# Performance work log

Hardware: AMD Instinct MI355X
Metric: run time of the kernel (lower is better)

The kernel has to match this reference:

```python
import math
import jax
import jax.numpy as jnp
from jax import lax

D_MODEL = 1024
BATCH = 8
SEQ = 4096
DEPTH = 4

MEM_LEN = 256
MAX_POS_OFFSET = 4096

DN_HEADS = 4
DN_HEAD_DIM = 128
DN_KEY_DIM = DN_HEADS * DN_HEAD_DIM
DN_QKV_DIM = 3 * DN_KEY_DIM
DN_CONV = 4
DN_CHUNK = 64

SW_HEADS = 8
SW_HEAD_DIM = 64
SW_DIM = SW_HEADS * SW_HEAD_DIM
SW_BRANCHES = ((128, 1), (512, 4), (2048, 16))
SW_BLOCK = 128
ROPE_THETA = 10000.0

IN_SPLITS = (DN_QKV_DIM, DN_KEY_DIM, DN_HEADS, DN_HEADS, SW_DIM, SW_DIM, SW_DIM)
HYB_IN = sum(IN_SPLITS)
HYB_MIX = DN_KEY_DIM + SW_DIM

S5_GROUP = 16
S5_GROUPS = D_MODEL // S5_GROUP
S5_STATE = 64

X_HEADS = 4
X_HEAD_DIM = D_MODEL // X_HEADS

FFN_HIDDEN = -(-8 * D_MODEL // (3 * 256)) * 256

N_EVEN = (DEPTH + 1) // 2
N_ODD = DEPTH // 2
DEEPNORM_ALPHA = (2 * DEPTH) ** 0.25
DEEPNORM_BETA = (8 * DEPTH) ** -0.25
LN_EPS = 1e-5
RMS_EPS = 1e-6


def _split_points(sizes):
    pts, acc = [], 0
    for s in sizes[:-1]:
        acc += s
        pts.append(acc)
    return pts


def layer_norm(x, g, b):
    xf = x.astype(jnp.float32)
    mu = xf.mean(-1, keepdims=True)
    var = jnp.square(xf - mu).mean(-1, keepdims=True)
    return (xf - mu) * lax.rsqrt(var + LN_EPS) * g.astype(jnp.float32) + b.astype(jnp.float32)


def post_norm(h, sub, g, b):
    return layer_norm(DEEPNORM_ALPHA * h.astype(jnp.float32) + sub.astype(jnp.float32), g, b).astype(h.dtype)


def rms_norm(x, g):
    xf = x.astype(jnp.float32)
    return xf * lax.rsqrt(jnp.mean(xf * xf, -1, keepdims=True) + RMS_EPS) * g.astype(jnp.float32)


def l2_normalize(x):
    xf = x.astype(jnp.float32)
    return xf * lax.rsqrt(jnp.sum(xf * xf, -1, keepdims=True) + RMS_EPS)


def causal_depthwise_conv(x, w):
    k, c = w.shape
    return lax.conv_general_dilated(
        x, w.astype(x.dtype)[:, None, :], window_strides=(1,), padding=[(k - 1, 0)],
        dimension_numbers=('NWC', 'WIO', 'NWC'), feature_group_count=c)


def rope(x, pos):
    d = x.shape[-1]
    inv_freq = ROPE_THETA ** (-jnp.arange(0, d, 2, dtype=jnp.float32) / d)
    ang = pos.astype(jnp.float32)[..., None] * inv_freq
    cos, sin = jnp.cos(ang)[:, :, None, :], jnp.sin(ang)[:, :, None, :]
    xf = x.astype(jnp.float32)
    x1, x2 = xf[..., : d // 2], xf[..., d // 2:]
    return jnp.concatenate([x1 * cos - x2 * sin, x2 * cos + x1 * sin], -1).astype(x.dtype)


def gated_delta_rule(q, k, v, g, beta):
    bsz, s, h, dk = q.shape
    dv = v.shape[-1]
    c = DN_CHUNK
    n = s // c

    def chunk(t):
        return t.reshape(bsz, n, c, h, -1).transpose(0, 3, 1, 2, 4)

    q = chunk(q) * (dk ** -0.5)
    k = chunk(k)
    v = chunk(v)
    g = jnp.cumsum(chunk(g[..., None])[..., 0], axis=-1)
    beta = chunk(beta[..., None])[..., 0]
    causal = jnp.tril(jnp.ones((c, c), dtype=bool))
    strict = jnp.tril(jnp.ones((c, c), dtype=bool), -1)
    decay = jnp.exp(jnp.where(causal, g[..., :, None] - g[..., None, :], -jnp.inf))
    k_beta = k * beta[..., None]
    lower = jnp.where(strict, jnp.einsum('bhnid,bhnjd->bhnij', k_beta, k), 0.0) * decay
    eye = jnp.eye(c, dtype=jnp.float32)
    rhs = jnp.concatenate([v * beta[..., None], k_beta * jnp.exp(g)[..., None]], axis=-1)
    sol = lax.linalg.triangular_solve(lower + eye, rhs, left_side=True, lower=True,
                                      unit_diagonal=True)
    u, w = sol[..., :dv], sol[..., dv:]
    intra = jnp.einsum('bhnid,bhnjd->bhnij', q, k) * decay
    q_dec = q * jnp.exp(g)[..., None]
    g_last = g[..., -1]
    k_dec = k * jnp.exp(g_last[..., None] - g)[..., None]

    def step(state, inp):
        q_c, w_c, u_c, k_c, a_c, gl = inp
        v_new = u_c - jnp.einsum('bhcd,bhde->bhce', w_c, state)
        out = (jnp.einsum('bhcd,bhde->bhce', q_c, state)
               + jnp.einsum('bhij,bhje->bhie', a_c, v_new))
        state = state * jnp.exp(gl)[..., None, None] + jnp.einsum('bhcd,bhce->bhde', k_c, v_new)
        return state, out

    xs = tuple(jnp.moveaxis(t, 2, 0) for t in (q_dec, w, u, k_dec, intra, g_last))
    state0 = jnp.zeros((bsz, h, dk, dv), jnp.float32)
    _, out = lax.scan(step, state0, xs)
    return out.transpose(1, 0, 3, 2, 4).reshape(bsz, s, h, dv)


def gated_deltanet(qkv, z, b_logit, a_logit, conv_w, a_log, dt_bias, norm_g):
    bsz, s, _ = qkv.shape
    qkv = jax.nn.silu(causal_depthwise_conv(qkv, conv_w))
    q, k, v = jnp.split(qkv, [DN_KEY_DIM, 2 * DN_KEY_DIM], axis=-1)
    heads = lambda t: t.reshape(bsz, s, DN_HEADS, DN_HEAD_DIM)
    q = l2_normalize(heads(q))
    k = l2_normalize(heads(k))
    v = heads(v).astype(jnp.float32)
    beta = jax.nn.sigmoid(b_logit.astype(jnp.float32))
    g = -jnp.exp(a_log.astype(jnp.float32)) * jax.nn.softplus(
        a_logit.astype(jnp.float32) + dt_bias.astype(jnp.float32))
    o = gated_delta_rule(q, k, v, g, beta)
    o = rms_norm(o, norm_g) * jax.nn.silu(heads(z).astype(jnp.float32))
    return o.reshape(bsz, s, DN_KEY_DIM)


def dilated_branch(q, k, v, window, dilation):
    bsz, s, h, d = q.shape
    steps = window // dilation
    span = dilation * SW_BLOCK
    s_pad = -(-s // span) * span
    length = s_pad // dilation
    nb = length // SW_BLOCK

    def to_blocks(t):
        t = jnp.pad(t, ((0, 0), (0, s_pad - s), (0, 0), (0, 0)))
        t = t.reshape(bsz, length, dilation, h, -1).transpose(0, 2, 1, 3, 4)
        return t.reshape(bsz, dilation, nb, SW_BLOCK, h, -1)

    def with_prev(t):
        prev = jnp.pad(t, ((0, 0), (0, 0), (1, 0), (0, 0), (0, 0), (0, 0)))[:, :, :-1]
        return jnp.concatenate([prev, t], axis=3)

    def from_blocks(t):
        t = t.reshape(bsz, dilation, length, h, -1).transpose(0, 2, 1, 3, 4)
        return t.reshape(bsz, s_pad, h, -1)[:, :s]

    qb = to_blocks(q)
    kw = with_prev(to_blocks(k))
    vw = with_prev(to_blocks(v))
    scores = jnp.einsum('brnqhd,brnkhd->brnhqk', qb, kw,
                        preferred_element_type=jnp.float32) * (d ** -0.5)
    qi = jnp.arange(SW_BLOCK)[:, None] + SW_BLOCK
    kj = jnp.arange(2 * SW_BLOCK)[None, :]
    dist = qi - kj
    blk = jnp.arange(nb)[:, None, None]
    valid = (dist >= 0) & (dist <= steps) & (blk * SW_BLOCK + kj - SW_BLOCK >= 0)
    scores = jnp.where(valid[None, None, :, None], scores, -jnp.inf)
    m = scores.max(-1, keepdims=True)
    p = jnp.exp(scores - m)
    l = p.sum(-1)
    o = jnp.einsum('brnhqk,brnkhd->brnqhd', p, vw.astype(jnp.float32))
    o = o / jnp.swapaxes(l, -1, -2)[..., None]
    lse = jnp.swapaxes(m[..., 0] + jnp.log(l), -1, -2)
    return from_blocks(o), from_blocks(lse[..., None])[..., 0]


def dilated_attention(q, k, v, pos):
    q = rope(q, pos)
    k = rope(k, pos)
    outs, lses = [], []
    for window, dilation in SW_BRANCHES:
        o, lse = dilated_branch(q, k, v, window, dilation)
        outs.append(o)
        lses.append(lse)
    wts = jax.nn.softmax(jnp.stack(lses), axis=0)[..., None]
    return jnp.sum(jnp.stack(outs) * wts, axis=0)


def delta_dilated_mixer(h, positions, w_in, conv_w, a_log, dt_bias, norm_g, w_out):
    bsz, s, _ = h.shape
    proj = h @ w_in
    dn_qkv, dn_z, dn_b, dn_a, sw_q, sw_k, sw_v = jnp.split(proj, _split_points(IN_SPLITS), axis=-1)
    a_out = gated_deltanet(dn_qkv, dn_z, dn_b, dn_a, conv_w, a_log, dt_bias, norm_g)
    heads = lambda t: t.reshape(bsz, s, SW_HEADS, SW_HEAD_DIM)
    b_out = dilated_attention(heads(sw_q), heads(sw_k), heads(sw_v), positions).reshape(bsz, s, SW_DIM)
    mixed = jnp.concatenate([a_out, b_out], axis=-1).astype(h.dtype)
    return mixed @ w_out


def _lin_rec_combine(e1, e2):
    a1, b1 = e1
    a2, b2 = e2
    return a1 * a2, a2 * b1 + b2


def s5_mixer(u, a_re, a_im, log_dt, b_re, b_im, c_re, c_im, d_skip, w_o, w_g):
    bsz, s, d = u.shape
    uf = u.astype(jnp.float32)
    ug = uf.reshape(bsz, s, S5_GROUPS, S5_GROUP)
    f32 = jnp.float32
    a = lax.complex(a_re.astype(f32), a_im.astype(f32))
    dt = jnp.exp(log_dt.astype(f32))[:, None]
    a_bar = jnp.exp(a * dt)
    b_bar = ((a_bar - 1.0) / a)[..., None] * lax.complex(b_re.astype(f32), b_im.astype(f32))
    bu = jnp.einsum('gph,bsgh->bsgp', b_bar, ug.astype(jnp.complex64))
    a_seq = jnp.broadcast_to(a_bar, (1, s) + a_bar.shape)
    _, states = lax.associative_scan(_lin_rec_combine, (a_seq, bu), axis=1)
    y = (jnp.einsum('ghp,bsgp->bsgh', c_re.astype(f32), states.real)
         - jnp.einsum('ghp,bsgp->bsgh', c_im.astype(f32), states.imag))
    y = y.reshape(bsz, s, d) + d_skip.astype(f32) * uf
    hid = jax.nn.gelu(y).astype(u.dtype)
    return (hid @ w_o) * jax.nn.sigmoid(hid @ w_g)


def memory_cross_attention(h, mem, wq, wk, wv, wo):
    bsz, s, _ = h.shape
    m = mem.shape[1]
    q = (h @ wq).reshape(bsz, s, X_HEADS, X_HEAD_DIM)
    k = (mem @ wk).reshape(bsz, m, X_HEADS, X_HEAD_DIM)
    v = (mem @ wv).reshape(bsz, m, X_HEADS, X_HEAD_DIM)
    scores = jnp.einsum('bqhd,bkhd->bhqk', q, k, preferred_element_type=jnp.float32) * (X_HEAD_DIM ** -0.5)
    p = jax.nn.softmax(scores, axis=-1)
    o = jnp.einsum('bhqk,bkhd->bqhd', p, v.astype(jnp.float32)).reshape(bsz, s, D_MODEL)
    return o.astype(h.dtype) @ wo


def swiglu(h, wg, wu, wd):
    return (jax.nn.silu(h @ wg) * (h @ wu)) @ wd


def setup_inputs(seed: int = 0) -> dict:
    key = jax.random.key(seed)
    keys = iter(jax.random.split(key, 48))
    f32 = jnp.float32

    def nrm(shape, scale):
        return jax.random.normal(next(keys), shape, f32) * scale

    def uni(shape, lo, hi):
        return jax.random.uniform(next(keys), shape, f32, lo, hi)

    def gain(shape):
        return 1.0 + nrm(shape, 0.02)
# ... rest of the reference not shown
```

## Files before the change

### kernel.hip

```cpp
#include <hip/hip_runtime.h>
#include <hip/hip_cooperative_groups.h>
#include <cstdio>
namespace cg = cooperative_groups;
#ifndef USE_XATTN_MFMA
#define USE_XATTN_MFMA 1
#endif
#ifndef USE_S5_GEMM
#define USE_S5_GEMM 1
#endif
#ifndef USE_DIL_MFMA
#define USE_DIL_MFMA 1
#endif

typedef unsigned short bf16_t;
using bf16x8 = __attribute__((ext_vector_type(8))) short;
using f32x4 = __attribute__((ext_vector_type(4))) float;
#define DI __device__ __forceinline__

constexpr int T_ = 32768, S_ = 4096;
constexpr size_t MiB = (size_t)1 << 20;
constexpr size_t SZ_SQ = (size_t)1024 * 1024, SZ_WIN = (size_t)3712 * 1024, SZ_GLU = (size_t)2048 * 1024,
                 SZ_GU = (size_t)5632 * 1024, SZ_WD = (size_t)1024 * 2816;
constexpr size_t SZ_COMMON = 4 * SZ_SQ + SZ_GU + SZ_WD;
constexpr size_t W_EVEN0 = 4 * SZ_COMMON;
// ... 19 lines not shown
constexpr size_t OFF_WB = OFF_HB;
constexpr size_t OFF_UB = OFF_HB + 32 * MiB;
constexpr size_t OFF_EG = OFF_KX;
constexpr size_t OFF_XQ = OFF_BIG;
constexpr size_t OFF_XO = OFF_BIG + 64 * MiB;
constexpr size_t OFF_ACT = OFF_BIG;
constexpr size_t OFF_HID = OFF_BIG;
constexpr size_t OFF_SIN = OFF_BIG + 64 * MiB;
constexpr size_t OFF_KTAB = OFF_BIG + 80 * MiB;
constexpr size_t OFF_ETAB = OFF_BIG + 82 * MiB;
constexpr size_t OFF_GTAB = OFF_BIG + 90 * MiB;
constexpr size_t OFF_AL = OFF_BIG + 98 * MiB;

struct Params {
  const float* x; const float* mem; const int* pos;
  const float* hyb_w_in; const float* dn_conv_w; const float* dn_a_log; const float* dn_dt_bias; const float* dn_norm_g; const float* hyb_w_out;
  const float* s5_a_re; const float* s5_a_im; const float* s5_log_dt; const float* s5_b_re; const float* s5_b_im; const float* s5_c_re; const float* s5_c_im;
  const float* s5_d; const float* s5_glu_wo; const float* s5_glu_wg;
  const float* ln_mix_g; const float* ln_mix_b;
  const float* xq_w; const float* xk_w; const float* xv_w; const float* xo_w; const float* ln_x_g; const float* ln_x_b;
  const float* ffn_wg; const float* ffn_wu; const float* ffn_wd; const float* ln_ffn_g; const float* ln_ffn_b;
  float* out; char* ws;
};

DI int TID() { int t = threadIdx.x; asm volatile("" : "+v"(t)); return t; }
DI int BID() { int t = blockIdx.x; asm volatile("" : "+s"(t)); return t; }
DI int GDIM() { int t = gridDim.x; asm volatile("" : "+s"(t)); return t; }
typedef float f32x2_t __attribute__((ext_vector_type(2)));
typedef __bf16 bf16x2_t __attribute__((ext_vector_type(2)));
DI bf16_t f2bf(float x) { return __builtin_bit_cast(bf16_t, (__bf16)x); }
DI float bf2f(bf16_t v) { return __uint_as_float(((unsigned)v) << 16); }
DI unsigned pack2(float a, float b) { f32x2_t v = {a, b}; return __builtin_bit_cast(unsigned, __builtin_convertvector(v, bf16x2_t)); }
using u32x4 = __attribute__((ext_vector_type(4))) unsigned;
using u32x2 = __attribute__((ext_vector_type(2))) unsigned;
DI bf16x8 pack8(f32x4 a, f32x4 b) {
  u32x4 t; t[0] = pack2(a[0], a[1]); t[1] = pack2(a[2], a[3]); t[2] = pack2(b[0], b[1]); t[3] = pack2(b[2], b[3]);
  return __builtin_bit_cast(bf16x8, t);
}
#define MFMA16(a, b, c) __builtin_amdgcn_mfma_f32_16x16x32_bf16((a), (b), (c), 0, 0, 0)
DI int kperm(int x) { return (x & ~31) | (((x >> 2) & 3) * 8 + ((x >> 4) & 1) * 4 + (x & 3)); }
DI float wave_sum(float v) { for (int o = 32; o > 0; o >>= 1) v += __shfl_xor(v, o); return v; }
DI float wave_max(float v) { for (int o = 32; o > 0; o >>= 1) v = fmaxf(v, __shfl_xor(v, o)); return v; }
DI float sigmoidf_(float x) { return __builtin_amdgcn_rcpf(1.f + __expf(-x)); }
DI float siluf_(float x) { return x * sigmoidf_(x); }
DI float softplusf_(float x) { return fmaxf(x, 0.f) + log1pf(__expf(-fabsf(x))); }
DI float gelu_tanh(float x) { float u = 0.7978845608028654f * (x + 0.044715f * x * x * x); return 0.5f * x * (1.f + tanhf(u)); }
// ... 228 lines not shown
        *(uint4*)(As + (lrow + 32 * i) * LDT + lkc) = ra0[i];
        *(uint4*)(Bs + (lrow + 32 * i) * LDT + lkc) = rb0[i];
      }
      __syncthreads();
    }
    epi(acc, m0 + wm * 64, n0 + wc * 64);
    if (!has_next) break;
    w = wnext; m0 = m1; n0 = n1;
  }
}

template <class F>
DI void for_tiles(int mtiles, int ntiles, F f) {
  const int xcd = BID() & 7, slot = BID() >> 3, nslot = GDIM() >> 3;
  const int per = (mtiles >> 3) * ntiles;
  for (int w = slot; w < per; w += nslot) {
    int mi = w / ntiles, ni = w - mi * ntiles;
    f((mi * 8 + xcd), ni);
  }
}

#define EPI_LOOP for (int mt = 0; mt < 4; ++mt) for (int nt = 0; nt < 4; ++nt) for (int r = 0; r < 4; ++r)

DI void epi_resid(const Params& p, f32x4 (&acc)[4][4], int rb, int cb) {
  const int lane = TID() & 63, l15 = lane & 15, quad = lane >> 4;
#pragma unroll
  for (int mt = 0; mt < 4; ++mt)
#pragma unroll
    for (int nt = 0; nt < 4; ++nt) {
      float4* ptr = (float4*)(p.out + (size_t)(rb + mt * 16 + l15) * 1024 + cb + nt * 16 + quad * 4);
      float4 h = *ptr;
      h.x = ALPHA * h.x + acc[mt][nt][0]; h.y = ALPHA * h.y + acc[mt][nt][1]; h.z = ALPHA * h.z + acc[mt][nt][2]; h.w = ALPHA * h.w + acc[mt][nt][3];
      *ptr = h;
    }
}
DI void epi_bf16(bf16_t* dst, int ld, f32x4 (&acc)[4][4], int rb, int cb) {
  const int lane = TID() & 63, l15 = lane & 15, quad = lane >> 4;
#pragma unroll
  for (int mt = 0; mt < 4; ++mt)
#pragma unroll
    for (int nt = 0; nt < 4; ++nt) {
      u32x2 v; v[0] = pack2(acc[mt][nt][0], acc[mt][nt][1]); v[1] = pack2(acc[mt][nt][2], acc[mt][nt][3]);
      *(u32x2*)(dst + (size_t)(rb + mt * 16 + l15) * ld + cb + nt * 16 + quad * 4) = v;
    }
}

struct PlainLoad {
  const bf16_t* base; int ld;
  DI uint4 operator()(int row, int ks, int kc) const { return *(const uint4*)((const char*)base + (unsigned)((row * ld + ks * 64 + kc) * 2)); }
};

DI void phase_proj(const Params& p, int i, bf16_t* smem) {
  const bf16_t* W = (const bf16_t*)(p.ws + OFF_W) + W_EVEN0 + (size_t)i * (SZ_WIN + SZ_SQ);
  PlainLoad al{(const bf16_t*)(p.ws + OFF_HB), 1024}, bl{W, 1024};
// ... 20 lines not shown
            o1[0] = pack2(x1[0] * c.x - x2[0] * sn.x, x1[1] * c.y - x2[1] * sn.y); o1[1] = pack2(x1[2] * c.z - x2[2] * sn.z, x1[3] * c.w - x2[3] * sn.w);
            o2[0] = pack2(x2[0] * c.x + x1[0] * sn.x, x2[1] * c.y + x1[1] * sn.y); o2[1] = pack2(x2[2] * c.z + x1[2] * sn.z, x2[3] * c.w + x1[3] * sn.w);
            *(u32x2*)(dst + (size_t)row * 512 + c0 + d) = o1;
            *(u32x2*)(dst + (size_t)row * 512 + c0 + d + 32) = o2;
          }
        }
      } else if (cb < 3584) epi_bf16(swv, 512, acc, rb, cb - 3072);
      else if (cb == 3584) {
        if (quad < 2) {
#pragma unroll
          for (int mt = 0; mt < 4; ++mt)
            *(float4*)(logit + (size_t)(rb + mt * 16 + l15) * 8 + quad * 4) = make_float4(acc[mt][0][0], acc[mt][0][1], acc[mt][0][2], acc[mt][0][3]);
        }
      }
    }, smem);
  }
}

DI void phase_dil_attn(const Params& p, int first, int nblk);

DI void phase_dn_prep(const Params& p, int i, char* smem) {
  bf16_t* qs = (bf16_t*)smem; bf16_t* ks = qs + 64 * 136; bf16_t* vs = ks + 64 * 136;
  float* Lm = (float*)(smem + 3 * 17408); float* beta = Lm + 64 * 68; float* gcum = beta + 64; float* egc = gcum + 64;
  const bf16_t* dnqkv = (const bf16_t*)(p.ws + OFF_DNQKV);
  const float* logit = (const float*)(p.ws + OFF_LOGIT);
  bf16_t* qd_g = (bf16_t*)(p.ws + OFF_QD); bf16_t* kd_g = (bf16_t*)(p.ws + OFF_KD); bf16_t* in_g = (bf16_t*)(p.ws + OFF_INTRA);
  bf16_t* w_g = (bf16_t*)(p.ws + OFF_WB); bf16_t* u_g = (bf16_t*)(p.ws + OFF_UB); float* eg_g = (float*)(p.ws + OFF_EG);
  const float* cw = p.dn_conv_w + (size_t)i * 4 * 1536;
  const int tid = TID(), wave = tid >> 6, lane = tid & 63, l15 = lane & 15, quad = lane >> 4;
  const float QS = 0.08838834764831845f;
  for (int item = BID(); item < 2048; item += GDIM()) {
    const int b = item >> 8, h = (item >> 6) & 3, n = item & 63;
    const int t0 = b * 4096 + n * 64, s0 = n * 64;
    const float A = __expf(p.dn_a_log[i * 4 + h]), dtb = p.dn_dt_bias[i * 4 + h];
    {
      float cw0[3][4], cw1[3][4], x0[3][4], x1[3][4];
#pragma unroll
      for (int which = 0; which < 3; ++which)
#pragma unroll
        for (int j = 0; j < 4; ++j) {
          const int col = which * 512 + h * 128 + lane * 2;
          cw0[which][j] = cw[j * 1536 + col]; cw1[which][j] = cw[j * 1536 + col + 1];
        }
      const int ilb = wave * 16;
#pragma unroll
      for (int which = 0; which < 3; ++which)
#pragma unroll
        for (int j = 0; j < 3; ++j) {
          const int sq = s0 + ilb - 3 + j;
          unsigned v = 0u;
// ... 83 lines not shown
      for (int k = 0; k < 32; ++k) {
        const int e = tid + 256 * k;
        const int ii = e >> 7, d = e & 127;
        qd_g[(size_t)item * 8192 + ii * 128 + kperm(d)] = f2bf(bf2f(qs[ii * 136 + d]) * QS * egc[ii]);
        const int d2 = e >> 6, i2 = e & 63;
        kd_g[(size_t)item * 8192 + d2 * 64 + kperm(i2)] = f2bf(bf2f(ks[i2 * 136 + d2]) * __expf(gl - gcum[i2]));
      }
      if (tid == 0) eg_g[item] = __expf(gl);
    }
    __syncthreads();
  }
}

DI bf16x8 ld2(const bf16_t* ptr) {
  u32x2 lo = *(const u32x2*)ptr, hi = *(const u32x2*)(ptr + 16);
  u32x4 t; t[0] = lo[0]; t[1] = lo[1]; t[2] = hi[0]; t[3] = hi[1];
  return __builtin_bit_cast(bf16x8, t);
}

DI void dn_chain_item(const Params& p, int item, bf16_t* smem) {
  const int tid = TID(), wave = tid >> 6, lane = tid & 63, l15 = lane & 15, quad = lane >> 4;
  const int bh = item >> 1, half = item & 1;
  const int e0 = half * 64 + wave * 16 + l15;
  const bf16_t* qd_g = (const bf16_t*)(p.ws + OFF_QD); const bf16_t* kd_g = (const bf16_t*)(p.ws + OFF_KD); const bf16_t* in_g = (const bf16_t*)(p.ws + OFF_INTRA);
  const bf16_t* w_g = (const bf16_t*)(p.ws + OFF_WB); bf16_t* u_g = (bf16_t*)(p.ws + OFF_UB); const float* eg_g = (const float*)(p.ws + OFF_EG);
  bf16_t* wl = smem; bf16_t* ql = wl + 64 * 136; bf16_t* kl = ql + 64 * 136; bf16_t* il = kl + 128 * 72; bf16_t* ul = il + 64 * 72;
  uint4 rw0, rw1, rw2, rw3, rq0, rq1, rq2, rq3, rk0, rk1, rk2, rk3, ri0, ri1, ru0, ru1;
#define CH_GLOAD(n_) do { const size_t ci_ = (size_t)bh * 64 + (n_); \
    const bf16_t* w_ = w_g + ci_ * 8192 + tid * 8; const bf16_t* q_ = qd_g + ci_ * 8192 + tid * 8; const bf16_t* k_ = kd_g + ci_ * 8192 + tid * 8; \
    rw0 = *(const uint4*)(w_); rw1 = *(const uint4*)(w_ + 2048); rw2 = *(const uint4*)(w_ + 4096); rw3 = *(const uint4*)(w_ + 6144); \
    rq0 = *(const uint4*)(q_); rq1 = *(const uint4*)(q_ + 2048); rq2 = *(const uint4*)(q_ + 4096); rq3 = *(const uint4*)(q_ + 6144); \
    rk0 = *(const uint4*)(k_); rk1 = *(const uint4*)(k_ + 2048); rk2 = *(const uint4*)(k_ + 4096); rk3 = *(const uint4*)(k_ + 6144); \
    ri0 = *(const uint4*)(in_g + ci_ * 4096 + tid * 8); ri1 = *(const uint4*)(in_g + ci_ * 4096 + 2048 + tid * 8); \
    ru0 = *(const uint4*)(u_g + ci_ * 8192 + (tid >> 3) * 128 + half * 64 + (tid & 7) * 8); \
    ru1 = *(const uint4*)(u_g + ci_ * 8192 + (32 + (tid >> 3)) * 128 + half * 64 + (tid & 7) * 8); } while (0)
#define CH_LSTORE() do { \
    bf16_t* w_ = wl + (tid >> 4) * 136 + (tid & 15) * 8; bf16_t* q_ = ql + (tid >> 4) * 136 + (tid & 15) * 8; bf16_t* k_ = kl + (tid >> 3) * 72 + (tid & 7) * 8; \
    *(uint4*)(w_) = rw0; *(uint4*)(w_ + 16 * 136) = rw1; *(uint4*)(w_ + 32 * 136) = rw2; *(uint4*)(w_ + 48 * 136) = rw3; \
    *(uint4*)(q_) = rq0; *(uint4*)(q_ + 16 * 136) = rq1; *(uint4*)(q_ + 32 * 136) = rq2; *(uint4*)(q_ + 48 * 136) = rq3; \
    *(uint4*)(k_) = rk0; *(uint4*)(k_ + 32 * 72) = rk1; *(uint4*)(k_ + 64 * 72) = rk2; *(uint4*)(k_ + 96 * 72) = rk3; \
    *(uint4*)(il + (tid >> 3) * 72 + (tid & 7) * 8) = ri0; *(uint4*)(il + (32 + (tid >> 3)) * 72 + (tid & 7) * 8) = ri1; \
    *(uint4*)(ul + (tid >> 3) * 72 + (tid & 7) * 8) = ru0; *(uint4*)(ul + (32 + (tid >> 3)) * 72 + (tid & 7) * 8) = ru1; } while (0)
  f32x4 S[8];
#pragma unroll
  for (int mt = 0; mt < 8; ++mt) S[mt] = f32x4{0.f, 0.f, 0.f, 0.f};
  CH_GLOAD(0);
  CH_LSTORE();
  __syncthreads();
// ... 62 lines not shown
      const size_t og = ((size_t)((b * 4 + h) * 64 + (sidx >> 6))) * 8192 + (sidx & 63) * 128 + lane * 2;
      ov[j] = *(const unsigned*)(ob + og);
      zv[j] = *(const unsigned*)(z + (size_t)item * 128 + lane * 2);
    }
#pragma unroll
    for (int j = 0; j < 4; ++j) {
      const float o0 = bf2f((bf16_t)(ov[j] & 0xffff)), o1 = bf2f((bf16_t)(ov[j] >> 16));
      const float z0 = bf2f((bf16_t)(zv[j] & 0xffff)), z1 = bf2f((bf16_t)(zv[j] >> 16));
      const float ms = wave_sum(o0 * o0 + o1 * o1) * (1.f / 128.f);
      const float rr = rsqrtf(ms + 1e-6f);
      *(unsigned*)(z + (size_t)(base + j) * 128 + lane * 2) = pack2(o0 * rr * g0 * siluf_(z0), o1 * rr * g1 * siluf_(z1));
    }
  }
}

struct MixLoad {
  const bf16_t* a; const bf16_t* b;
  DI uint4 operator()(int row, int ks, int kc) const {
    const unsigned off = (unsigned)((row * 512 + (ks & 7) * 64 + kc) * 2);
    return *(const uint4*)((const char*)((ks < 8) ? a : b) + off);
  }
};

DI void phase_wout(const Params& p, int i, bf16_t* smem) {
  const bf16_t* W = (const bf16_t*)(p.ws + OFF_W) + W_EVEN0 + (size_t)i * (SZ_WIN + SZ_SQ) + SZ_WIN;
  MixLoad al{(const bf16_t*)(p.ws + OFF_Z), (const bf16_t*)(p.ws + OFF_SWQ)};
  PlainLoad bl{W, 1024};
  {
    gemm_stream(256, 8, 16, al, bl, [&](f32x4 (&acc)[4][4], int rb, int cb) { epi_resid(p, acc, rb, cb); }, smem);
  }
}

template <int R>
DI void ln_rows(const Params& p, int row0, const float* g, const float* b, int lane) {
  bf16_t* hb = (bf16_t*)(p.ws + OFF_HB);
  float4 v[R][4];
#pragma unroll
  for (int j = 0; j < R; ++j)
#pragma unroll
    for (int i = 0; i < 4; ++i) v[j][i] = ((const float4*)(p.out + (size_t)(row0 + j) * 1024))[lane + 64 * i];
  float4 gg[4], bb[4];
#pragma unroll
  for (int i = 0; i < 4; ++i) { gg[i] = ((const float4*)g)[lane + 64 * i]; bb[i] = ((const float4*)b)[lane + 64 * i]; }
#pragma unroll
  for (int j = 0; j < R; ++j) {
    float s = 0.f;
#pragma unroll
    for (int i = 0; i < 4; ++i) s += v[j][i].x + v[j][i].y + v[j][i].z + v[j][i].w;
    const float mu = wave_sum(s) * (1.f / 1024.f);
    float q = 0.f;
#pragma unroll
    for (int i = 0; i < 4; ++i) { float a = v[j][i].x - mu, b2 = v[j][i].y - mu, c = v[j][i].z - mu, d = v[j][i].w - mu; q += a * a + b2 * b2 + c * c + d * d; }
    const float rstd = rsqrtf(wave_sum(q) * (1.f / 1024.f) + 1e-5f);
    float4* y = (float4*)(p.out + (size_t)(row0 + j) * 1024);
#pragma unroll
    for (int i = 0; i < 4; ++i) {
      float4 o;
      o.x = (v[j][i].x - mu) * rstd * gg[i].x + bb[i].x; o.y = (v[j][i].y - mu) * rstd * gg[i].y + bb[i].y;
      o.z = (v[j][i].z - mu) * rstd * gg[i].z + bb[i].z; o.w = (v[j][i].w - mu) * rstd * gg[i].w + bb[i].w;
      y[lane + 64 * i] = o;
      uint2 ob; ob.x = pack2(o.x, o.y); ob.y = pack2(o.z, o.w);
      ((uint2*)(hb + (size_t)(row0 + j) * 1024))[lane + 64 * i] = ob;
    }
  }
}
DI void phase_ln(const Params& p, const float* g, const float* b) {
  const int wave = TID() >> 6, lane = TID() & 63;
  for (int row = (BID() * 4 + wave) * 4; row < T_; row += GDIM() * 16) ln_rows<4>(p, row, g, b, lane);
}

DI void phase_s5_naive(const Params& p, int i) {
  const int wave = TID() >> 6, lane = TID() & 63;
  bf16_t* hid = (bf16_t*)(p.ws + OFF_HID);
  for (int base = BID() * 4; base < 512; base += GDIM() * 4) {
    const int item = base + wave, b = item >> 6, g = item & 63;
    const int gp = (i * 64 + g) * 64 + lane;
    const double dt = exp((double)p.s5_log_dt[i * 64 + g]);
    const double are = p.s5_a_re[gp], aim = p.s5_a_im[gp];
    const double lr = are * dt, li = aim * dt;
    const double kk = rint(li * 0.15915494309189535);
    const double red = li - kk * 6.283185307179586;
    const double e = exp(lr);
    const double abr = e * cos(red), abi = e * sin(red);
    const double den = are * are + aim * aim;
    const double nr = abr - 1.0, ni = abi;
    const double cfr = (nr * are + ni * aim) / den, cfi = (ni * are - nr * aim) / den;
    float bbr[16], bbi[16], cr[16], ci[16];
#pragma unroll
    for (int h = 0; h < 16; ++h) {
      const double br = p.s5_b_re[(size_t)gp * 16 + h], bi = p.s5_b_im[(size_t)gp * 16 + h];
      bbr[h] = (float)(cfr * br - cfi * bi); bbi[h] = (float)(cfr * bi + cfi * br);
// ... 107 lines not shown
      for (int mt = 0; mt < 4; ++mt)
#pragma unroll
        for (int nt = 0; nt < 4; ++nt)
#pragma unroll
          for (int r = 0; r < 4; ++r) endbuf[(rb + mt * 16 + l15) * 129 + cb + nt * 16 + quad * 4 + r] = acc[mt][nt][r];
    }, smem);
    __syncthreads();
    if (TID() < 64) {
      const int pp = TID();
      const float2 a = AL[g * 64 + pp];
      float sr = 0.f, si = 0.f;
      for (int n = 0; n < 128; ++n) {
        bf16_t* dst = sin_ + ((size_t)g * 1024 + b * 128 + n) * 128;
        dst[pp] = f2bf(sr); dst[64 + pp] = f2bf(si);
        const float er = endbuf[pp * 129 + n], ei = endbuf[(64 + pp) * 129 + n];
        const float nr = a.x * sr - a.y * si + er, ni = a.x * si + a.y * sr + ei;
        sr = nr; si = ni;
      }
    }
    __syncthreads();
  }
}

DI void phase_s5_y(const Params& p, int i, bf16_t* smem) {
  const bf16_t* Ktab = (const bf16_t*)(p.ws + OFF_KTAB); const bf16_t* Gtab = (const bf16_t*)(p.ws + OFF_GTAB);
  const bf16_t* hb = (const bf16_t*)(p.ws + OFF_HB); const bf16_t* sin_ = (const bf16_t*)(p.ws + OFF_SIN);
  bf16_t* hid = (bf16_t*)(p.ws + OFF_HID);
  for (int w = BID(); w < 2048; w += GDIM()) {
    const int g = w >> 5, mtile = (w >> 3) & 3, b = w & 7;
    const int nT = mtile * 2 + 2;
    auto al = [=](int row, int ks, int kc) -> uint4 {
      if (ks < nT) {
        const int k = ks * 64 + kc, sidx = k >> 4, hi0 = k & 15, t = row >> 4, ho = row & 15;
        if (t >= sidx) return *(const uint4*)((const char*)Ktab + (unsigned)(((((g * 32 + (t - sidx)) * 16 + ho) * 16) + hi0) * 2));
        return make_uint4(0, 0, 0, 0);
      }
      return *(const uint4*)((const char*)Gtab + (unsigned)((((g * 512 + row) * 128) + (ks - nT) * 64 + kc) * 2));
    };
    auto bl = [=](int n, int ks, int kc) -> uint4 {
      if (ks < nT) {
        const int k = ks * 64 + kc, sidx = k >> 4, hi0 = k & 15;
        return *(const uint4*)((const char*)hb + (unsigned)(((b * 4096 + n * 32 + sidx) * 1024 + g * 16 + hi0) * 2));
      }
      return *(const uint4*)((const char*)sin_ + (unsigned)((((g * 1024 + b * 128 + n) * 128) + (ks - nT) * 64 + kc) * 2));
    };
    gemm_tile(0, mtile * 128, nT + 2, bl, al, [&](f32x4 (&acc)[4][4], int rb, int cb) {
      const int lane = TID() & 63, l15 = lane & 15, quad = lane >> 4;
      const float4 dsk = *(const float4*)(p.s5_d + i * 1024 + g * 16 + quad * 4);
#pragma unroll
      for (int mt = 0; mt < 4; ++mt)
#pragma unroll
        for (int nt = 0; nt < 4; ++nt) {
          const int t = (cb + nt * 16) >> 4, n = rb + mt * 16 + l15;
          const size_t tok = (size_t)b * 4096 + n * 32 + t;
          const float4 u = *(const float4*)(p.out + tok * 1024 + g * 16 + quad * 4);
          u32x2 v;
          v[0] = pack2(gelu_tanh(acc[mt][nt][0] + dsk.x * u.x), gelu_tanh(acc[mt][nt][1] + dsk.y * u.y));
          v[1] = pack2(gelu_tanh(acc[mt][nt][2] + dsk.z * u.z), gelu_tanh(acc[mt][nt][3] + dsk.w * u.w));
          *(u32x2*)(hid + tok * 1024 + g * 16 + quad * 4) = v;
        }
    }, smem);
  }
}

DI void phase_glu(const Params& p, int i, bf16_t* smem) {
  const bf16_t* W = (const bf16_t*)(p.ws + OFF_W) + W_ODD0 + (size_t)i * SZ_GLU;
  PlainLoad al{(const bf16_t*)(p.ws + OFF_HID), 1024}, bl{W, 1024};
  {
    gemm_stream(256, 16, 16, al, bl, [&](f32x4 (&acc)[4][4], int rb, int cb) {
      const int lane = TID() & 63, l15 = lane & 15, quad = lane >> 4;
#pragma unroll
      for (int mt = 0; mt < 4; ++mt)
#pragma unroll
        for (int np = 0; np < 2; ++np) {
          float4* ptr = (float4*)(p.out + (size_t)(rb + mt * 16 + l15) * 1024 + (cb >> 1) + np * 16 + quad * 4);
          float4 h = *ptr;
          h.x = ALPHA * h.x + acc[mt][2 * np][0] * sigmoidf_(acc[mt][2 * np + 1][0]);
          h.y = ALPHA * h.y + acc[mt][2 * np][1] * sigmoidf_(acc[mt][2 * np + 1][1]);
          h.z = ALPHA * h.z + acc[mt][2 * np][2] * sigmoidf_(acc[mt][2 * np + 1][2]);
          h.w = ALPHA * h.w + acc[mt][2 * np][3] * sigmoidf_(acc[mt][2 * np + 1][3]);
          *ptr = h;
        }
    }, smem);
  }
}

DI void phase_xproj(const Params& p, int l, bf16_t* smem) {
  const bf16_t* wc = (const bf16_t*)(p.ws + OFF_W) + (size_t)l * SZ_COMMON;
  {
    PlainLoad al{(const bf16_t*)(p.ws + OFF_HB), 1024}, bl{wc, 1024};
    bf16_t* q = (bf16_t*)(p.ws + OFF_XQ);
    gemm_stream(256, 8, 16, al, bl, [&](f32x4 (&acc)[4][4], int rb, int cb) { epi_bf16(q, 1024, acc, rb, cb); }, smem);
  }
  {
    const float* memf = p.mem;
    auto al = [=](int row, int ks, int kc) -> uint4 {
      const float4* src = (const float4*)((const char*)memf + (unsigned)((row * 1024 + ks * 64 + kc) * 4));
      float4 a = src[0], b2 = src[1];
      return make_uint4(pack2(a.x, a.y), pack2(a.z, a.w), pack2(b2.x, b2.y), pack2(b2.z, b2.w));
// ... 147 lines not shown
#pragma unroll
    for (int j = 0; j < 8; ++j) {
      const int c = (2 * s2 + (j >> 2)) * 16 + quad * 4 + (j & 3);
      int kap = tok0 - W + R * c;
      kap = min(max(kap, 0), 4095);
      vv[j] = *(const u32x2*)(swv + (rowbase + kap) * 512 + h * 64 + 4 * l15);
    }
#pragma unroll
    for (int t4 = 0; t4 < 4; ++t4) {
      u32x4 t;
#pragma unroll
      for (int m = 0; m < 4; ++m) {
        const unsigned a = vv[2 * m][t4 >> 1], b2 = vv[2 * m + 1][t4 >> 1];
        t[m] = (t4 & 1) ? ((a >> 16) | (b2 & 0xffff0000u)) : ((a & 0xffffu) | (b2 << 16));
      }
      o[t4] = MFMA16(__builtin_bit_cast(bf16x8, t), pf, o[t4]);
    }
    __builtin_amdgcn_sched_barrier(0);
  }
}

DI void phase_dil_attn(const Params& p, int first, int nblk) {
  const int wave = TID() >> 6, lane = TID() & 63, l15 = lane & 15, quad = lane >> 4;
  bf16_t* swq = (bf16_t*)(p.ws + OFF_SWQ); const bf16_t* swk = (const bf16_t*)(p.ws + OFF_SWK); const bf16_t* swv = (const bf16_t*)(p.ws + OFF_SWV);
  for (int item = first; item < 4096; item += nblk) {
    const int b = item >> 9, h = (item >> 6) & 7, rho = (item >> 2) & 15, gq = item & 3;
    const int tok0 = (gq * 4 + wave) * 256 + rho;
    const size_t rowbase = (size_t)b * 4096;
    const size_t tq = rowbase + tok0 + 16 * l15;
    bf16x8 qf[2];
    qf[0] = *(const bf16x8*)(swq + tq * 512 + h * 64 + quad * 8);
    qf[1] = *(const bf16x8*)(swq + tq * 512 + h * 64 + 32 + quad * 8);
    float m = -1e30f, l = 0.f;
    f32x4 o[4];
#pragma unroll
    for (int dt = 0; dt < 4; ++dt) o[dt] = f32x4{0.f, 0.f, 0.f, 0.f};
    dil_branch<16, 9>(swk, swv, rowbase, h, tok0, qf, m, l, o, l15, quad);
    dil_branch<4, 12>(swk, swv, rowbase, h, tok0, qf, m, l, o, l15, quad);
    dil_branch<1, 24>(swk, swv, rowbase, h, tok0, qf, m, l, o, l15, quad);
    l += __shfl_xor(l, 16); l += __shfl_xor(l, 32);
    const float il = 1.f / l;
    u32x4 w0, w1;
    w0[0] = pack2(o[0][0] * il, o[1][0] * il); w0[1] = pack2(o[2][0] * il, o[3][0] * il);
    w0[2] = pack2(o[0][1] * il, o[1][1] * il); w0[3] = pack2(o[2][1] * il, o[3][1] * il);
    w1[0] = pack2(o[0][2] * il, o[1][2] * il); w1[1] = pack2(o[2][2] * il, o[3][2] * il);
    w1[2] = pack2(o[0][3] * il, o[1][3] * il); w1[3] = pack2(o[2][3] * il, o[3][3] * il);
    *(u32x4*)(swq + tq * 512 + h * 64 + quad * 16) = w0;
    *(u32x4*)(swq + tq * 512 + h * 64 + quad * 16 + 8) = w1;
  }
}

DI void phase_xo(const Params& p, int l, bf16_t* smem) {
  const bf16_t* wc = (const bf16_t*)(p.ws + OFF_W) + (size_t)l * SZ_COMMON + 3 * SZ_SQ;
  PlainLoad al{(const bf16_t*)(p.ws + OFF_XO), 1024}, bl{wc, 1024};
  {
    gemm_stream(256, 8, 16, al, bl, [&](f32x4 (&acc)[4][4], int rb, int cb) { epi_resid(p, acc, rb, cb); }, smem);
  }
}

DI void phase_ffn_gu(const Params& p, int l, bf16_t* smem) {
  const bf16_t* W = (const bf16_t*)(p.ws + OFF_W) + (size_t)l * SZ_COMMON + 4 * SZ_SQ;
  PlainLoad al{(const bf16_t*)(p.ws + OFF_HB), 1024}, bl{W, 1024};
  bf16_t* act = (bf16_t*)(p.ws + OFF_ACT);
  {
    gemm_stream(256, 44, 16, al, bl, [&](f32x4 (&acc)[4][4], int rb, int cb) {
      const int lane = TID() & 63, l15 = lane & 15, quad = lane >> 4;
#pragma unroll
      for (int mt = 0; mt < 4; ++mt)
#pragma unroll
        for (int np = 0; np < 2; ++np) {
          u32x2 v;
          v[0] = pack2(siluf_(acc[mt][2 * np][0]) * acc[mt][2 * np + 1][0], siluf_(acc[mt][2 * np][1]) * acc[mt][2 * np + 1][1]);
          v[1] = pack2(siluf_(acc[mt][2 * np][2]) * acc[mt][2 * np + 1][2], siluf_(acc[mt][2 * np][3]) * acc[mt][2 * np + 1][3]);
          *(u32x2*)(act + (size_t)(rb + mt * 16 + l15) * 2816 + (cb >> 1) + np * 16 + quad * 4) = v;
        }
    }, smem);
  }
}
DI void phase_ffn_down(const Params& p, int l, bf16_t* smem) {
  const bf16_t* W = (const bf16_t*)(p.ws + OFF_W) + (size_t)l * SZ_COMMON + 4 * SZ_SQ + SZ_GU;
  PlainLoad al{(const bf16_t*)(p.ws + OFF_ACT), 2816}, bl{W, 2816};
  {
    gemm_stream(256, 8, 44, al, bl, [&](f32x4 (&acc)[4][4], int rb, int cb) { epi_resid(p, acc, rb, cb); }, smem);
  }
}


#define XB_TMO      128
#define XB_XCNT(j)  (256  + 64 * (j))
#define XB_XSUB(j)  (1280 + 64 * (j))
#define XB_XGEN(j)  (2304 + 64 * (j))
#define XB_TOP      3328
#define XB_TOPGEN   3392
#define XCD_BAR_WORDS 3456
#define XB_SPIN_CAP (1u << 22)
#define LAS __attribute__((address_space(3)))
DI unsigned xb_ld(unsigned* p) { return __hip_atomic_load(p, __ATOMIC_RELAXED, __HIP_MEMORY_SCOPE_AGENT); }
DI unsigned xb_add(unsigned* p, unsigned v) { return __hip_atomic_fetch_add(p, v, __ATOMIC_RELAXED, __HIP_MEMORY_SCOPE_AGENT); }
DI unsigned xb_xcc_id() { return (unsigned)__builtin_amdgcn_s_getreg((3 << 11) | 20) & 0xFu; }
#define XB_SPIN(cond, bar) do { unsigned _sp = 0; while (cond) { __builtin_amdgcn_s_sleep(1); \
    if ((++_sp & 255u) == 0u) { if (xb_ld(&(bar)[XB_TMO])) break; if (_sp > XB_SPIN_CAP) { atomicAdd(&(bar)[XB_TMO], 1u); break; } } } } while (0)
struct XcdBarrier { unsigned* bar; unsigned x; volatile LAS unsigned* st; };
DI XcdBarrier xcd_barrier_post(unsigned* bar, volatile LAS unsigned* st) {
  XcdBarrier b; b.bar = bar; b.x = xb_xcc_id(); b.st = st;
  if (threadIdx.x == 0) (void)xb_add(&bar[XB_XCNT(b.x)], 1u);
  return b;
// ... 38 lines not shown
    }
  }
  __syncthreads();
}

__global__ void __launch_bounds__(256, 2) fwd_megakernel(Params p) {
  cg::grid_group grid = cg::this_grid();
  __shared__ __attribute__((aligned(16))) char smem_raw[2 * 2 * 128 * LDT * 2];
  bf16_t* sm16 = (bf16_t*)smem_raw; float* sm32 = (float*)smem_raw;

  __shared__ uint4 xb_words;
  if (threadIdx.x == 0) xb_words = make_uint4(0u, 0u, 0u, 0u);
  __syncthreads();
  XcdBarrier xb = xcd_barrier_post((unsigned*)(p.ws + OFF_BAR), (volatile LAS unsigned*)&xb_words);
  phase_prologue(p, sm32);
  grid.sync();
  for (int l = 0; l < 4; ++l) {
    const int i = l >> 1;
    if ((l & 1) == 0) {
      phase_proj(p, i, sm16); xcd_barrier(xb);
      phase_dn_prep(p, i, smem_raw); xcd_barrier(xb);
      phase_mix(p, i, sm16); xcd_barrier(xb);
      phase_dn_post(p, i); xcd_barrier(xb);
      phase_wout(p, i, sm16); xcd_barrier(xb);
    } else {
#if USE_S5_GEMM
      phase_s5_tables(p, i, sm32); xcd_barrier(xb);
      phase_s5_end(p, sm16); xcd_barrier(xb);
      phase_s5_y(p, i, sm16); xcd_barrier(xb);
#else
      phase_s5_naive(p, i); xcd_barrier(xb);
#endif
      phase_glu(p, i, sm16); xcd_barrier(xb);
    }
    phase_ln(p, p.ln_mix_g + l * 1024, p.ln_mix_b + l * 1024); xcd_barrier(xb);
    phase_xproj(p, l, sm16); xcd_barrier(xb);
    phase_xattn(p, sm16); xcd_barrier(xb);
    phase_xo(p, l, sm16); xcd_barrier(xb);
    phase_ln(p, p.ln_x_g + l * 1024, p.ln_x_b + l * 1024); xcd_barrier(xb);
    phase_ffn_gu(p, l, sm16); xcd_barrier(xb);
    phase_ffn_down(p, l, sm16); xcd_barrier(xb);
    phase_ln(p, p.ln_ffn_g + l * 1024, p.ln_ffn_b + l * 1024); xcd_barrier(xb);
  }
}

extern "C" void kernel_launch(void* const* d_in, const int* in_sizes, int n_in, void* d_out, int out_size, void* d_ws, size_t ws_size,
                              hipStream_t stream) {
  static int grid_blocks = 0;
  if (!grid_blocks) {
    int dev = 0, cus = 0, per_cu = 0;
    hipGetDevice(&dev);
    hipDeviceGetAttribute(&cus, hipDeviceAttributeMultiprocessorCount, dev);
    hipOccupancyMaxActiveBlocksPerMultiprocessor(&per_cu, fwd_megakernel, 256, 0);
    if (per_cu > 2) per_cu = 2;
    if (per_cu < 1) per_cu = 1;
    grid_blocks = cus * per_cu;
    grid_blocks -= grid_blocks % 8;
  }
  Params p{};
  const float** pf = (const float**)&p;
  for (int i = 0; i < 32; ++i) pf[i] = (const float*)d_in[i];
  p.pos = (const int*)d_in[2];
  p.out = (float*)d_out; p.ws = (char*)d_ws;
  hipMemsetAsync((char*)d_ws + OFF_BAR, 0, XCD_BAR_WORDS * sizeof(unsigned), stream);
  void* args[] = {&p};
// ... 4 lines not shown
```

Measured before the change: 8.789 ms.

## Defer LayerNorm fp32 writeback by storing row stats and recomputing in epilogues

LayerNorm phases now store per-row mean and rstd in a small ring of stat slots and skip writing the fp32 normalized output, except after the final layer. Downstream residual epilogues (wout, xo, ffn_down, glu, s5_y) read the pre-norm fp32 buffer and apply the normalization on the fly from the stored stats, gamma and beta. This removes a full fp32 T x 1024 write per LayerNorm, at the cost of extra gamma/beta/stat loads and arithmetic in each epilogue. Workspace pointers are also passed through an asm barrier to keep them in scalar registers.

```diff
diff --git a/kernel.hip b/kernel.hip
--- a/kernel.hip
+++ b/kernel.hip
@@ -65,6 +65,7 @@
   const float* ffn_wg; const float* ffn_wu; const float* ffn_wd; const float* ln_ffn_g; const float* ln_ffn_b;
   float* out; char* ws;
 };
+DI char* WS(const Params& p) { char* w = p.ws; asm volatile("" : "+s"(w)); return w; }
 
 DI int TID() { int t = threadIdx.x; asm volatile("" : "+v"(t)); return t; }
 DI int BID() { int t = blockIdx.x; asm volatile("" : "+s"(t)); return t; }
@@ -339,14 +340,26 @@
 
 #define EPI_LOOP for (int mt = 0; mt < 4; ++mt) for (int nt = 0; nt < 4; ++nt) for (int r = 0; r < 4; ++r)
 
-DI void epi_resid(const Params& p, f32x4 (&acc)[4][4], int rb, int cb) {
+struct LnRef { const float* g; const float* b; int slot; };
+constexpr size_t OFF_LNST = 510 * MiB;
+DI float4 ln_h4(const Params& p, const LnRef& r, int row, int col, float4 y) {
+  if (r.slot < 0) return y;
+  const float2 st = ((const float2*)(p.ws + OFF_LNST))[(size_t)r.slot * T_ + row];
+  const float4 g = *(const float4*)(r.g + col), b = *(const float4*)(r.b + col);
+  float4 h;
+  h.x = (y.x - st.x) * st.y * g.x + b.x; h.y = (y.y - st.x) * st.y * g.y + b.y;
+  h.z = (y.z - st.x) * st.y * g.z + b.z; h.w = (y.w - st.x) * st.y * g.w + b.w;
+  return h;
+}
+DI void epi_resid(const Params& p, const LnRef& lr, f32x4 (&acc)[4][4], int rb, int cb) {
   const int lane = TID() & 63, l15 = lane & 15, quad = lane >> 4;
 #pragma unroll
   for (int mt = 0; mt < 4; ++mt)
 #pragma unroll
     for (int nt = 0; nt < 4; ++nt) {
-      float4* ptr = (float4*)(p.out + (size_t)(rb + mt * 16 + l15) * 1024 + cb + nt * 16 + quad * 4);
-      float4 h = *ptr;
+      const int row = rb + mt * 16 + l15, col = cb + nt * 16 + quad * 4;
+      float4* ptr = (float4*)(p.out + (size_t)row * 1024 + col);
+      float4 h = ln_h4(p, lr, row, col, *ptr);
       h.x = ALPHA * h.x + acc[mt][nt][0]; h.y = ALPHA * h.y + acc[mt][nt][1]; h.z = ALPHA * h.z + acc[mt][nt][2]; h.w = ALPHA * h.w + acc[mt][nt][3];
       *ptr = h;
     }
@@ -413,10 +426,10 @@
 DI void phase_dn_prep(const Params& p, int i, char* smem) {
   bf16_t* qs = (bf16_t*)smem; bf16_t* ks = qs + 64 * 136; bf16_t* vs = ks + 64 * 136;
   float* Lm = (float*)(smem + 3 * 17408); float* beta = Lm + 64 * 68; float* gcum = beta + 64; float* egc = gcum + 64;
-  const bf16_t* dnqkv = (const bf16_t*)(p.ws + OFF_DNQKV);
-  const float* logit = (const float*)(p.ws + OFF_LOGIT);
-  bf16_t* qd_g = (bf16_t*)(p.ws + OFF_QD); bf16_t* kd_g = (bf16_t*)(p.ws + OFF_KD); bf16_t* in_g = (bf16_t*)(p.ws + OFF_INTRA);
-  bf16_t* w_g = (bf16_t*)(p.ws + OFF_WB); bf16_t* u_g = (bf16_t*)(p.ws + OFF_UB); float* eg_g = (float*)(p.ws + OFF_EG);
+  const bf16_t* dnqkv = (const bf16_t*)(WS(p) + OFF_DNQKV);
+  const float* logit = (const float*)(WS(p) + OFF_LOGIT);
+  bf16_t* qd_g = (bf16_t*)(WS(p) + OFF_QD); bf16_t* kd_g = (bf16_t*)(WS(p) + OFF_KD); bf16_t* in_g = (bf16_t*)(WS(p) + OFF_INTRA);
+  bf16_t* w_g = (bf16_t*)(WS(p) + OFF_WB); bf16_t* u_g = (bf16_t*)(WS(p) + OFF_UB); float* eg_g = (float*)(WS(p) + OFF_EG);
   const float* cw = p.dn_conv_w + (size_t)i * 4 * 1536;
   const int tid = TID(), wave = tid >> 6, lane = tid & 63, l15 = lane & 15, quad = lane >> 4;
   const float QS = 0.08838834764831845f;
@@ -546,8 +559,8 @@
   const int tid = TID(), wave = tid >> 6, lane = tid & 63, l15 = lane & 15, quad = lane >> 4;
   const int bh = item >> 1, half = item & 1;
   const int e0 = half * 64 + wave * 16 + l15;
-  const bf16_t* qd_g = (const bf16_t*)(p.ws + OFF_QD); const bf16_t* kd_g = (const bf16_t*)(p.ws + OFF_KD); const bf16_t* in_g = (const bf16_t*)(p.ws + OFF_INTRA);
-  const bf16_t* w_g = (const bf16_t*)(p.ws + OFF_WB); bf16_t* u_g = (bf16_t*)(p.ws + OFF_UB); const float* eg_g = (const float*)(p.ws + OFF_EG);
+  const bf16_t* qd_g = (const bf16_t*)(WS(p) + OFF_QD); const bf16_t* kd_g = (const bf16_t*)(WS(p) + OFF_KD); const bf16_t* in_g = (const bf16_t*)(WS(p) + OFF_INTRA);
+  const bf16_t* w_g = (const bf16_t*)(WS(p) + OFF_WB); bf16_t* u_g = (bf16_t*)(WS(p) + OFF_UB); const float* eg_g = (const float*)(WS(p) + OFF_EG);
   bf16_t* wl = smem; bf16_t* ql = wl + 64 * 136; bf16_t* kl = ql + 64 * 136; bf16_t* il = kl + 128 * 72; bf16_t* ul = il + 64 * 72;
   uint4 rw0, rw1, rw2, rw3, rq0, rq1, rq2, rq3, rk0, rk1, rk2, rk3, ri0, ri1, ru0, ru1;
 #define CH_GLOAD(n_) do { const size_t ci_ = (size_t)bh * 64 + (n_); \
@@ -656,18 +669,19 @@
   }
 };
 
-DI void phase_wout(const Params& p, int i, bf16_t* smem) {
+DI void phase_wout(const Params& p, int i, bf16_t* smem, LnRef lr) {
   const bf16_t* W = (const bf16_t*)(p.ws + OFF_W) + W_EVEN0 + (size_t)i * (SZ_WIN + SZ_SQ) + SZ_WIN;
   MixLoad al{(const bf16_t*)(p.ws + OFF_Z), (const bf16_t*)(p.ws + OFF_SWQ)};
   PlainLoad bl{W, 1024};
   {
-    gemm_stream(256, 8, 16, al, bl, [&](f32x4 (&acc)[4][4], int rb, int cb) { epi_resid(p, acc, rb, cb); }, smem);
+    gemm_stream(256, 8, 16, al, bl, [&](f32x4 (&acc)[4][4], int rb, int cb) { epi_resid(p, lr, acc, rb, cb); }, smem);
   }
 }
 
 template <int R>
-DI void ln_rows(const Params& p, int row0, const float* g, const float* b, int lane) {
+DI void ln_rows(const Params& p, int row0, const float* g, const float* b, int lane, int slot, bool final_out) {
   bf16_t* hb = (bf16_t*)(p.ws + OFF_HB);
+  float2* lnst = (float2*)(p.ws + OFF_LNST) + (size_t)slot * T_;
   float4 v[R][4];
 #pragma unroll
   for (int j = 0; j < R; ++j)
@@ -686,21 +700,22 @@
 #pragma unroll
     for (int i = 0; i < 4; ++i) { float a = v[j][i].x - mu, b2 = v[j][i].y - mu, c = v[j][i].z - mu, d = v[j][i].w - mu; q += a * a + b2 * b2 + c * c + d * d; }
     const float rstd = rsqrtf(wave_sum(q) * (1.f / 1024.f) + 1e-5f);
+    if (lane == 0) lnst[row0 + j] = make_float2(mu, rstd);
     float4* y = (float4*)(p.out + (size_t)(row0 + j) * 1024);
 #pragma unroll
     for (int i = 0; i < 4; ++i) {
       float4 o;
       o.x = (v[j][i].x - mu) * rstd * gg[i].x + bb[i].x; o.y = (v[j][i].y - mu) * rstd * gg[i].y + bb[i].y;
       o.z = (v[j][i].z - mu) * rstd * gg[i].z + bb[i].z; o.w = (v[j][i].w - mu) * rstd * gg[i].w + bb[i].w;
-      y[lane + 64 * i] = o;
+      if (final_out) y[lane + 64 * i] = o;
       uint2 ob; ob.x = pack2(o.x, o.y); ob.y = pack2(o.z, o.w);
       ((uint2*)(hb + (size_t)(row0 + j) * 1024))[lane + 64 * i] = ob;
     }
   }
 }
-DI void phase_ln(const Params& p, const float* g, const float* b) {
+DI void phase_ln(const Params& p, const float* g, const float* b, int slot, bool final_out) {
   const int wave = TID() >> 6, lane = TID() & 63;
-  for (int row = (BID() * 4 + wave) * 4; row < T_; row += GDIM() * 16) ln_rows<4>(p, row, g, b, lane);
+  for (int row = (BID() * 4 + wave) * 4; row < T_; row += GDIM() * 16) ln_rows<4>(p, row, g, b, lane, slot, final_out);
 }
 
 DI void phase_s5_naive(const Params& p, int i) {
@@ -854,7 +869,7 @@
   }
 }
 
-DI void phase_s5_y(const Params& p, int i, bf16_t* smem) {
+DI void phase_s5_y(const Params& p, int i, bf16_t* smem, LnRef lr) {
   const bf16_t* Ktab = (const bf16_t*)(p.ws + OFF_KTAB); const bf16_t* Gtab = (const bf16_t*)(p.ws + OFF_GTAB);
   const bf16_t* hb = (const bf16_t*)(p.ws + OFF_HB); const bf16_t* sin_ = (const bf16_t*)(p.ws + OFF_SIN);
   bf16_t* hid = (bf16_t*)(p.ws + OFF_HID);
@@ -885,7 +900,7 @@
         for (int nt = 0; nt < 4; ++nt) {
           const int t = (cb + nt * 16) >> 4, n = rb + mt * 16 + l15;
           const size_t tok = (size_t)b * 4096 + n * 32 + t;
-          const float4 u = *(const float4*)(p.out + tok * 1024 + g * 16 + quad * 4);
+          const float4 u = ln_h4(p, lr, (int)tok, g * 16 + quad * 4, *(const float4*)(p.out + tok * 1024 + g * 16 + quad * 4));
           u32x2 v;
           v[0] = pack2(gelu_tanh(acc[mt][nt][0] + dsk.x * u.x), gelu_tanh(acc[mt][nt][1] + dsk.y * u.y));
           v[1] = pack2(gelu_tanh(acc[mt][nt][2] + dsk.z * u.z), gelu_tanh(acc[mt][nt][3] + dsk.w * u.w));
@@ -895,7 +910,7 @@
   }
 }
 
-DI void phase_glu(const Params& p, int i, bf16_t* smem) {
+DI void phase_glu(const Params& p, int i, bf16_t* smem, LnRef lr) {
   const bf16_t* W = (const bf16_t*)(p.ws + OFF_W) + W_ODD0 + (size_t)i * SZ_GLU;
   PlainLoad al{(const bf16_t*)(p.ws + OFF_HID), 1024}, bl{W, 1024};
   {
@@ -905,8 +920,9 @@
       for (int mt = 0; mt < 4; ++mt)
 #pragma unroll
         for (int np = 0; np < 2; ++np) {
-          float4* ptr = (float4*)(p.out + (size_t)(rb + mt * 16 + l15) * 1024 + (cb >> 1) + np * 16 + quad * 4);
-          float4 h = *ptr;
+          const int row = rb + mt * 16 + l15, col = (cb >> 1) + np * 16 + quad * 4;
+          float4* ptr = (float4*)(p.out + (size_t)row * 1024 + col);
+          float4 h = ln_h4(p, lr, row, col, *ptr);
           h.x = ALPHA * h.x + acc[mt][2 * np][0] * sigmoidf_(acc[mt][2 * np + 1][0]);
           h.y = ALPHA * h.y + acc[mt][2 * np][1] * sigmoidf_(acc[mt][2 * np + 1][1]);
           h.z = ALPHA * h.z + acc[mt][2 * np][2] * sigmoidf_(acc[mt][2 * np + 1][2]);
@@ -1100,7 +1116,7 @@
 
 DI void phase_dil_attn(const Params& p, int first, int nblk) {
   const int wave = TID() >> 6, lane = TID() & 63, l15 = lane & 15, quad = lane >> 4;
-  bf16_t* swq = (bf16_t*)(p.ws + OFF_SWQ); const bf16_t* swk = (const bf16_t*)(p.ws + OFF_SWK); const bf16_t* swv = (const bf16_t*)(p.ws + OFF_SWV);
+  bf16_t* swq = (bf16_t*)(WS(p) + OFF_SWQ); const bf16_t* swk = (const bf16_t*)(WS(p) + OFF_SWK); const bf16_t* swv = (const bf16_t*)(WS(p) + OFF_SWV);
   for (int item = first; item < 4096; item += nblk) {
     const int b = item >> 9, h = (item >> 6) & 7, rho = (item >> 2) & 15, gq = item & 3;
     const int tok0 = (gq * 4 + wave) * 256 + rho;
@@ -1128,11 +1144,11 @@
   }
 }
 
-DI void phase_xo(const Params& p, int l, bf16_t* smem) {
+DI void phase_xo(const Params& p, int l, bf16_t* smem, LnRef lr) {
   const bf16_t* wc = (const bf16_t*)(p.ws + OFF_W) + (size_t)l * SZ_COMMON + 3 * SZ_SQ;
   PlainLoad al{(const bf16_t*)(p.ws + OFF_XO), 1024}, bl{wc, 1024};
   {
-    gemm_stream(256, 8, 16, al, bl, [&](f32x4 (&acc)[4][4], int rb, int cb) { epi_resid(p, acc, rb, cb); }, smem);
+    gemm_stream(256, 8, 16, al, bl, [&](f32x4 (&acc)[4][4], int rb, int cb) { epi_resid(p, lr, acc, rb, cb); }, smem);
   }
 }
 
@@ -1155,11 +1171,11 @@
     }, smem);
   }
 }
-DI void phase_ffn_down(const Params& p, int l, bf16_t* smem) {
+DI void phase_ffn_down(const Params& p, int l, bf16_t* smem, LnRef lr) {
   const bf16_t* W = (const bf16_t*)(p.ws + OFF_W) + (size_t)l * SZ_COMMON + 4 * SZ_SQ + SZ_GU;
   PlainLoad al{(const bf16_t*)(p.ws + OFF_ACT), 2816}, bl{W, 2816};
   {
-    gemm_stream(256, 8, 44, al, bl, [&](f32x4 (&acc)[4][4], int rb, int cb) { epi_resid(p, acc, rb, cb); }, smem);
+    gemm_stream(256, 8, 44, al, bl, [&](f32x4 (&acc)[4][4], int rb, int cb) { epi_resid(p, lr, acc, rb, cb); }, smem);
   }
 }
 
@@ -1244,25 +1260,25 @@
       phase_dn_prep(p, i, smem_raw); xcd_barrier(xb);
       phase_mix(p, i, sm16); xcd_barrier(xb);
       phase_dn_post(p, i); xcd_barrier(xb);
-      phase_wout(p, i, sm16); xcd_barrier(xb);
+      phase_wout(p, i, sm16, LnRef{p.ln_ffn_g + (l > 0 ? l - 1 : 0) * 1024, p.ln_ffn_b + (l > 0 ? l - 1 : 0) * 1024, l == 0 ? -1 : ((l * 3 - 1) & 3)}); xcd_barrier(xb);
     } else {
 #if USE_S5_GEMM
       phase_s5_tables(p, i, sm32); xcd_barrier(xb);
       phase_s5_end(p, sm16); xcd_barrier(xb);
-      phase_s5_y(p, i, sm16); xcd_barrier(xb);
+      phase_s5_y(p, i, sm16, LnRef{p.ln_ffn_g + (l - 1) * 1024, p.ln_ffn_b + (l - 1) * 1024, (l * 3 - 1) & 3}); xcd_barrier(xb);
 #else
       phase_s5_naive(p, i); xcd_barrier(xb);
 #endif
-      phase_glu(p, i, sm16); xcd_barrier(xb);
-    }
-    phase_ln(p, p.ln_mix_g + l * 1024, p.ln_mix_b + l * 1024); xcd_barrier(xb);
+      phase_glu(p, i, sm16, LnRef{p.ln_ffn_g + (l - 1) * 1024, p.ln_ffn_b + (l - 1) * 1024, (l * 3 - 1) & 3}); xcd_barrier(xb);
+    }
+    phase_ln(p, p.ln_mix_g + l * 1024, p.ln_mix_b + l * 1024, (l * 3) & 3, false); xcd_barrier(xb);
     phase_xproj(p, l, sm16); xcd_barrier(xb);
     phase_xattn(p, sm16); xcd_barrier(xb);
-    phase_xo(p, l, sm16); xcd_barrier(xb);
-    phase_ln(p, p.ln_x_g + l * 1024, p.ln_x_b + l * 1024); xcd_barrier(xb);
+    phase_xo(p, l, sm16, LnRef{p.ln_mix_g + l * 1024, p.ln_mix_b + l * 1024, (l * 3) & 3}); xcd_barrier(xb);
+    phase_ln(p, p.ln_x_g + l * 1024, p.ln_x_b + l * 1024, (l * 3 + 1) & 3, false); xcd_barrier(xb);
     phase_ffn_gu(p, l, sm16); xcd_barrier(xb);
-    phase_ffn_down(p, l, sm16); xcd_barrier(xb);
-    phase_ln(p, p.ln_ffn_g + l * 1024, p.ln_ffn_b + l * 1024); xcd_barrier(xb);
+    phase_ffn_down(p, l, sm16, LnRef{p.ln_x_g + l * 1024, p.ln_x_b + l * 1024, (l * 3 + 1) & 3}); xcd_barrier(xb);
+    phase_ln(p, p.ln_ffn_g + l * 1024, p.ln_ffn_b + l * 1024, (l * 3 + 2) & 3, l == 3); xcd_barrier(xb);
   }
 }
 
```

Result: no change. 8.693 ms (-1.1%).
